# Performance work log

Hardware: AMD Instinct MI355X
Metric: run time of the kernel (lower is better)

Reference implementation:

```python
"""Hybrid streaming-encoder trunk: DEPTH post-norm (DeepNorm) layers, each a single
mixer sub-layer made of three parallel head groups that read the same residual
stream through ONE combined input projection and write through ONE output
projection:
  A  gated linear attention (GLA, low-rank data-dependent decay, chunk-wise state)
  B  differential softmax attention (two maps, learned lambda, per-head RMSNorm)
  C  DSA-style sparse attention: lightweight relu indexer -> top-k key selection ->
     gathered latent (MLA / multi-query form) attention
Every branch output is multiplied by a SiLU gate path of its own width.
All mixing is chunk-causal with CHUNK = 64 (a frame sees its own chunk and all
earlier chunks). No positional encoding.
Inputs : x (BATCH, SEQ, D_MODEL) float32 plus per-layer parameters stacked on a
         leading DEPTH axis.
Output : (BATCH, SEQ, D_MODEL)
"""
import math
import jax, jax.numpy as jnp
from jax import lax

D_MODEL = 4096
BATCH = 1
SEQ = 16384
DEPTH = 4

CHUNK = 64
Q_BLOCK = 128
D_MIX = D_MODEL

GLA_HEADS = 4
GLA_DV = D_MIX // 2 // GLA_HEADS
GLA_DK = GLA_DV // 2
GLA_GATE_RANK = 16
GLA_TAU = 16.0

DIFF_HEADS = 4
DIFF_DV = D_MIX // 4 // DIFF_HEADS
DIFF_DQK = DIFF_DV // 2

SPA_HEADS = 8
SPA_DV = D_MIX // 4 // SPA_HEADS
SPA_LAT = 256
IDX_HEADS = 16
IDX_DIM = 64
IDX_TOPK_MAX = 256

LN_EPS = 1e-5
RMS_EPS = 1e-6

IN_WIDTHS = (
    GLA_HEADS * GLA_DK,
    GLA_HEADS * GLA_DK,
    GLA_HEADS * GLA_DV,
    GLA_GATE_RANK,
    GLA_HEADS * GLA_DV,
    DIFF_HEADS * 2 * DIFF_DQK,
    DIFF_HEADS * 2 * DIFF_DQK,
    DIFF_HEADS * DIFF_DV,
    DIFF_HEADS * DIFF_DV,
    SPA_HEADS * SPA_LAT,
    SPA_LAT,
    IDX_HEADS * IDX_DIM,
    IDX_DIM,
    IDX_HEADS,
    SPA_HEADS * SPA_DV,
)
N_IN = sum(IN_WIDTHS)


def _split_points():
    pts, acc = [], 0
    for w in IN_WIDTHS[:-1]:
        acc += w
        pts.append(acc)
    return pts


def _layernorm(x, g, b):
    xf = x.astype(jnp.float32)
    mu = jnp.mean(xf, axis=-1, keepdims=True)
    var = jnp.mean(jnp.square(xf - mu), axis=-1, keepdims=True)
    y = (xf - mu) * lax.rsqrt(var + LN_EPS) * g.astype(jnp.float32) + b.astype(jnp.float32)
    return y.astype(x.dtype)


def _rmsnorm(x, g):
    xf = x.astype(jnp.float32)
    y = xf * lax.rsqrt(jnp.mean(jnp.square(xf), axis=-1, keepdims=True) + RMS_EPS) * g.astype(jnp.float32)
    return y.astype(x.dtype)


def _to_blocks(t, nb):
    b = t.shape[0]
    return jnp.moveaxis(t.reshape(b, nb, Q_BLOCK, *t.shape[2:]), 1, 0)


def _gla(q, k, v, a_lr, w_gate2, b_gate, norm_g):
    """Chunk-causal GLA: every frame of chunk c reads the gated state after chunk c.
    S_t = diag(alpha_t) S_{t-1} + k_t v_t^T,  alpha_t = sigmoid(x W1 W2 + b)^(1/tau)."""
    f32 = jnp.float32
    bsz, s, _ = q.shape
    nc = s // CHUNK
    shp_k = (bsz, nc, CHUNK, GLA_HEADS, GLA_DK)
    q = q.astype(f32).reshape(shp_k) * (GLA_DK ** -0.5)
    k = k.astype(f32).reshape(shp_k)
    v = v.astype(f32).reshape(bsz, nc, CHUNK, GLA_HEADS, GLA_DV)
    z = (a_lr @ w_gate2 + b_gate).astype(f32)
    log_a = (jax.nn.log_sigmoid(z) / GLA_TAU).reshape(shp_k)
    cum = jnp.cumsum(log_a, axis=2)
    total = cum[:, :, -1]
    k_dec = k * jnp.exp(total[:, :, None] - cum)

    def step(state, inp):
        q_c, k_c, v_c, tot_c = inp
        state = jnp.exp(tot_c)[..., None] * state + jnp.einsum('bchk,bchv->bhkv', k_c, v_c)
        o_c = jnp.einsum('bchk,bhkv->bchv', q_c, state)
        return state, o_c

    xs = (jnp.moveaxis(q, 1, 0), jnp.moveaxis(k_dec, 1, 0), jnp.moveaxis(v, 1, 0), jnp.moveaxis(total, 1, 0))
    s0 = jnp.zeros((bsz, GLA_HEADS, GLA_DK, GLA_DV), f32)
    _, o = lax.scan(step, s0, xs)
    o = jnp.moveaxis(o, 0, 1).reshape(bsz, s, GLA_HEADS, GLA_DV)
    o = _rmsnorm(o, norm_g)
    return o.reshape(bsz, s, GLA_HEADS * GLA_DV)


def _diff_attn(q, k, v, lam_params, norm_g, lam_init):
    """Differential attention with block-causal chunk mask, 128-query blocks."""
    bsz, s, _ = q.shape
    nb = s // Q_BLOCK
    q = q.reshape(bsz, s, DIFF_HEADS, 2, DIFF_DQK)
    k = k.reshape(bsz, s, DIFF_HEADS, 2, DIFF_DQK)
    v = v.reshape(bsz, s, DIFF_HEADS, DIFF_DV)
    lp = lam_params.astype(jnp.float32)
    lam = jnp.exp(jnp.sum(lp[0] * lp[1])) - jnp.exp(jnp.sum(lp[2] * lp[3])) + lam_init
    k_chunk = jnp.arange(s) // CHUNK
    scale = DIFF_DQK ** -0.5

    def block(args):
        q_blk, i = args
        q_chunk = (i * Q_BLOCK + jnp.arange(Q_BLOCK)) // CHUNK
        mask = k_chunk[None, :] <= q_chunk[:, None]
        sc = jnp.einsum('bqhmd,bkhmd->bhmqk', q_blk, k).astype(jnp.float32) * scale
        p = jax.nn.softmax(jnp.where(mask, sc, -jnp.inf), axis=-1)
        a = p[:, :, 0] - lam * p[:, :, 1]
        return jnp.einsum('bhqk,bkhd->bqhd', a.astype(v.dtype), v)

    o = lax.map(block, (_to_blocks(q, nb), jnp.arange(nb)))
    o = jnp.moveaxis(o, 0, 1).reshape(bsz, s, DIFF_HEADS, DIFF_DV)
    o = _rmsnorm(o, norm_g) * (1.0 - lam_init)
    return o.reshape(bsz, s, DIFF_HEADS * DIFF_DV)


def _sparse_attn(q, c_kv, iq, ik, iw, kv_norm_g, ik_ln_g, ik_ln_b, w_uv):
    """Indexer I[t,s] = sum_h w[t,h] relu(q_idx[t,h].k_idx[s]); keep top-k chunk-admissible
    keys per query, gather their latent vectors, multi-query attention in latent space,
    per-head value up-projection."""
    bsz, s, _ = q.shape
    nb = s // Q_BLOCK
    topk = min(IDX_TOPK_MAX, s // 4)
    c = _rmsnorm(c_kv, kv_norm_g)
    ik = _layernorm(ik, ik_ln_g, ik_ln_b)
    q = q.reshape(bsz, s, SPA_HEADS, SPA_LAT)
    iq = iq.reshape(bsz, s, IDX_HEADS, IDX_DIM)
    iw = iw.astype(jnp.float32) * (IDX_HEADS ** -0.5)
    k_chunk = jnp.arange(s) // CHUNK

    def block(args):
        q_blk, iq_blk, iw_blk, i = args
        q_chunk = (i * Q_BLOCK + jnp.arange(Q_BLOCK)) // CHUNK
        admissible = k_chunk[None, :] <= q_chunk[:, None]
        rel = jax.nn.relu(jnp.einsum('bqhd,bsd->bqhs', iq_blk, ik).astype(jnp.float32)) * (IDX_DIM ** -0.5)
        score = jnp.einsum('bqhs,bqh->bqs', rel, iw_blk)
        score = jnp.where(admissible[None], score, -jnp.inf)
        _, idx = lax.top_k(score, topk)
        valid = k_chunk[idx] <= q_chunk[None, :, None]
        c_sel = jax.vmap(lambda cb, ib: cb[ib])(c, idx)
        sc = jnp.einsum('bqhd,bqkd->bqhk', q_blk, c_sel).astype(jnp.float32) * (SPA_LAT ** -0.5)
        p = jax.nn.softmax(jnp.where(valid[:, :, None, :], sc, -jnp.inf), axis=-1).astype(c.dtype)
        o_lat = jnp.einsum('bqhk,bqkd->bqhd', p, c_sel)
        return jnp.einsum('bqhd,hde->bqhe', o_lat, w_uv)

    o = lax.map(block, (_to_blocks(q, nb), _to_blocks(iq, nb), _to_blocks(iw, nb), jnp.arange(nb)))
    o = jnp.moveaxis(o, 0, 1)
    return o.reshape(bsz, s, SPA_HEADS * SPA_DV)


def setup_inputs(seed: int = 0) -> dict:
    key = jax.random.key(seed)
    ks = jax.random.split(key, 16)
    f32 = jnp.float32
    beta = (8.0 * DEPTH) ** -0.25
    nrm = lambda k, shp, sc: jax.random.normal(k, shp, f32) * sc
    return {
        "x": nrm(ks[0], (BATCH, SEQ, D_MODEL), 1.0),
        "w_in": nrm(ks[1], (DEPTH, D_MODEL, N_IN), D_MODEL ** -0.5),
        "w_out": nrm(ks[2], (DEPTH, D_MIX, D_MODEL), beta * D_MIX ** -0.5),
        "gla_w_gate2": nrm(ks[3], (DEPTH, GLA_GATE_RANK, GLA_HEADS * GLA_DK), GLA_GATE_RANK ** -0.5),
        "gla_b_gate": nrm(ks[4], (DEPTH, GLA_HEADS * GLA_DK), 0.1),
        "gla_norm_g": 1.0 + nrm(ks[5], (DEPTH, GLA_DV), 0.02),
        "diff_lambda": nrm(ks[6], (DEPTH, 4, DIFF_DQK), 0.1),
        "diff_norm_g": 1.0 + nrm(ks[7], (DEPTH, DIFF_DV), 0.02),
        "spa_kv_norm_g": 1.0 + nrm(ks[8], (DEPTH, SPA_LAT), 0.02),
        "spa_ik_ln_g": 1.0 + nrm(ks[9], (DEPTH, IDX_DIM), 0.02),
        "spa_ik_ln_b": nrm(ks[10], (DEPTH, IDX_DIM), 0.02),
        "spa_w_uv": nrm(ks[11], (DEPTH, SPA_HEADS, SPA_LAT, SPA_DV), SPA_LAT ** -0.5),
        "post_ln_g": 1.0 + nrm(ks[12], (DEPTH, D_MODEL), 0.02),
        "post_ln_b": nrm(ks[13], (DEPTH, D_MODEL), 0.02),
    }


def reference(x, w_in, w_out, gla_w_gate2, gla_b_gate, gla_norm_g, diff_lambda, diff_norm_g,
              spa_kv_norm_g, spa_ik_ln_g, spa_ik_ln_b, spa_w_uv, post_ln_g, post_ln_b):
    alpha = (2.0 * DEPTH) ** 0.25
    pts = _split_points()
    for l in range(DEPTH):
        h = x @ w_in[l]
        (aq, ak, av, aa, ag, bq, bk, bv, bg, cq, ckv, ciq, cik, ciw, cg) = jnp.split(h, pts, axis=-1)
        o_a = _gla(aq, ak, av, aa, gla_w_gate2[l], gla_b_gate[l], gla_norm_g[l])
        o_a = (o_a.astype(jnp.float32) * jax.nn.silu(ag.astype(jnp.float32))).astype(x.dtype)
        lam_init = 0.8 - 0.6 * math.exp(-0.3 * l)
        o_b = _diff_attn(bq, bk, bv, diff_lambda[l], diff_norm_g[l], lam_init)
        o_b = (o_b.astype(jnp.float32) * jax.nn.silu(bg.astype(jnp.float32))).astype(x.dtype)
        o_c = _sparse_attn(cq, ckv, ciq, cik, ciw, spa_kv_norm_g[l], spa_ik_ln_g[l], spa_ik_ln_b[l], spa_w_uv[l])
        o_c = (o_c.astype(jnp.float32) * jax.nn.silu(cg.astype(jnp.float32))).astype(x.dtype)
        y = jnp.concatenate([o_a, o_b, o_c], axis=-1) @ w_out[l]
        x = _layernorm(alpha * x + y, post_ln_g[l], post_ln_b[l])
    return x
```

## Files before the change

### kernel.hip

```cpp
#include <hip/hip_runtime.h>
#include <cstdio>
#include <cstdint>

#define GAS __attribute__((address_space(1)))
#define LAS __attribute__((address_space(3)))
typedef unsigned short bf16_t;
typedef short s16x4 __attribute__((ext_vector_type(4)));
typedef float f32x16 __attribute__((ext_vector_type(16)));
typedef unsigned u32x2 __attribute__((ext_vector_type(2)));
typedef GAS unsigned gu32;

__device__ __forceinline__ int hw_lane() { int r; asm volatile("v_mbcnt_lo_u32_b32 %0, -1, 0\n\tv_mbcnt_hi_u32_b32 %0, -1, %0" : "=v"(r)); return r; }

constexpr int SEQ = 16384, DM = 4096, DEPTH = 4, NIN = 14688, NPAD = 14848;
constexpr int CHUNK = 64, NCHUNK = SEQ / CHUNK;
constexpr int C_AQ = 0, C_AK = 1024, C_AV = 2048, C_AG = 4096, C_BQ = 6144, C_BK = 7168, C_BV = 8192, C_BG = 9216, C_CQ = 10240,
              C_CKV = 12288, C_CIQ = 12544, C_CG = 13568, C_CIK = 14592, C_AA = 14656, C_CIW = 14672;
__host__ __device__ __forceinline__ int srccol(int n) {
    if (n < 4096) return n;
    if (n < 6144) return n + 16;
    if (n < 13568) return n + 16;
    if (n < 14592) return n + 96;
    if (n < 14656) return n - 1008;
    if (n < 14672) return n - 10560;
// ... 462 lines not shown
typedef __bf16 bf16x2v __attribute__((ext_vector_type(2)));
typedef float f32x2 __attribute__((ext_vector_type(2)));
__device__ __forceinline__ unsigned cvtpk_c(float lo, float hi) { f32x2 v = {lo, hi}; bf16x2v b = __builtin_convertvector(v, bf16x2v); return __builtin_bit_cast(unsigned, b); }
__device__ __forceinline__ float bf2f(unsigned b) { return __uint_as_float(b << 16); }
__device__ __forceinline__ float bflo(unsigned w) { return __uint_as_float(w << 16); }
__device__ __forceinline__ float bfhi(unsigned w) { return __uint_as_float(w & 0xffff0000u); }
__device__ __forceinline__ bf16x8 pack8f(float a0, float a1, float a2, float a3, float a4, float a5, float a6, float a7) {
    u32x4 w = {cvtpk_c(a0, a1), cvtpk_c(a2, a3), cvtpk_c(a4, a5), cvtpk_c(a6, a7)}; return __builtin_bit_cast(bf16x8, w); }
__device__ __forceinline__ float bperm_f(int src_lane, float v) { return __int_as_float(__builtin_amdgcn_ds_bpermute(src_lane << 2, __float_as_int(v))); }
__device__ __forceinline__ float wave_sum(float v) {
    const int ln = hw_lane();
#pragma unroll
    for (int o = 1; o < 64; o <<= 1) v += bperm_f(ln ^ o, v);
    return v;
}
__device__ __forceinline__ float silu(float x) { return x / (1.f + __expf(-x)); }
#define MFMA16(a, b, c) __builtin_amdgcn_mfma_f32_16x16x32_bf16((a), (b), (c), 0, 0, 0)
#define MFMA32(a, b, c) __builtin_amdgcn_mfma_f32_32x32x16_bf16((a), (b), (c), 0, 0, 0)

struct Frame {
    LAS unsigned char* lds;
    volatile LAS unsigned* MISC;
    gu32* ctl;
    unsigned char* ws;
    int wave, vcu, G;
};
#define B_WTIN(F)  ((bf16_t*)((F).ws + WS_WTIN))
#define B_WTOUT(F) ((bf16_t*)((F).ws + WS_WTOUT))
#define B_WUVT(F)  ((bf16_t*)((F).ws + WS_WUVT))
#define B_XB(F)    ((bf16_t*)((F).ws + WS_XB))
// ... 44 lines not shown
    const f32x4* xs = (const f32x4*)x_in;
    for (size_t i = (size_t)gw * 64 + hw_lane(); i < (size_t)SEQ * DM / 8; i += (size_t)NGW * 64) {
        const f32x4 a = xs[2 * i], b = xs[2 * i + 1];
        u32x4 o = {cvtpk_c(a[0], a[1]), cvtpk_c(a[2], a[3]), cvtpk_c(b[0], b[1]), cvtpk_c(b[2], b[3])};
        *(u32x4*)(B_XB(F) + 8 * i) = o;
    }
}

__device__ __forceinline__ void prep_phase(Frame& F, int l, const float* w_gate2, const float* b_gate, const float* kv_g, const float* ik_g, const float* ik_b) {
    int lane_ = hw_lane(); asm volatile("" : "+v"(lane_));
    const int gw = F.vcu * NWAVES + F.wave, NGW = F.G * NWAVES, lane = lane_;
    const bf16_t* H = B_H(F);
    {
        const float* kvg = kv_g + l * 256; const float* ikg = ik_g + l * 64; const float* ikb = ik_b + l * 64;
        const f32x4 g4 = *(const f32x4*)(kvg + 4 * lane); const float g1 = ikg[lane], b1 = ikb[lane];
        for (int t = gw; t < SEQ; t += NGW) {
            const bf16_t* hr = H + (size_t)t * NPAD;
            const u32x2 raw = *(const u32x2*)(hr + C_CKV + 4 * lane);
            const float v0 = bflo(raw.x), v1 = bfhi(raw.x), v2 = bflo(raw.y), v3 = bfhi(raw.y);
            const float ss = wave_sum((v0 * v0 + v1 * v1) + (v2 * v2 + v3 * v3));
            const float rs = rsqrtf(ss * (1.f / 256.f) + 1e-6f);
            u32x2 o; o.x = cvtpk_c(v0 * rs * g4[0], v1 * rs * g4[1]); o.y = cvtpk_c(v2 * rs * g4[2], v3 * rs * g4[3]);
            *(u32x2*)(B_CN(F) + (size_t)t * 256 + 4 * lane) = o;
            const float x = bf2f(hr[C_CIK + lane]);
            const float mu = wave_sum(x) * (1.f / 64.f); const float d = x - mu;
            const float var = wave_sum(d * d) * (1.f / 64.f);
            const float y = d * rsqrtf(var + 1e-5f) * g1 + b1;
            B_IKN(F)[(size_t)t * 64 + lane] = (bf16_t)(cvtpk_c(y, 0.f) & 0xffffu);
        }
    }
    {
        LAS float* aas = (LAS float*)(F.lds + F.wave * 16384);
        const float* W2 = w_gate2 + (size_t)l * 16 * 1024; const float* BG = b_gate + (size_t)l * 1024;
        for (int u = gw; u < NCHUNK * 16; u += NGW) {
            const int c = u >> 4, dk = (u & 15) * 64 + lane;
            { const bf16_t* ap = H + (size_t)(64 * c + lane) * NPAD + C_AA;
              const bf16x8 a0 = *(const bf16x8*)ap, a1 = *(const bf16x8*)(ap + 8);
#pragma unroll
              for (int j = 0; j < 8; ++j) { aas[lane * 16 + j] = bf2f((unsigned short)a0[j]); aas[lane * 16 + 8 + j] = bf2f((unsigned short)a1[j]); } }
            float w2[16];
#pragma unroll
            for (int r = 0; r < 16; ++r) w2[r] = W2[r * 1024 + dk];
            const float bgv = BG[dk];
            LDS_WAIT();
            float total = 0.f;
            for (int t = 0; t < 64; ++t) {
                float z = bgv;
#pragma unroll
                for (int r = 0; r < 16; ++r) z += aas[t * 16 + r] * w2[r];
                total += (fminf(z, 0.f) - log1pf(expf(-fabsf(z)))) * (1.f / 16.f);
            }
            B_DEC(F)[(size_t)c * 1024 + dk] = expf(total);
            float run = 0.f;
            for (int t8 = 0; t8 < 8; ++t8) {
                float kd[8];
#pragma unroll
                for (int j = 0; j < 8; ++j) { const int t = 8 * t8 + j;
                    float z = bgv;
#pragma unroll
                    for (int r = 0; r < 16; ++r) z += aas[t * 16 + r] * w2[r];
                    run += (fminf(z, 0.f) - log1pf(expf(-fabsf(z)))) * (1.f / 16.f);
                    kd[j] = bf2f(H[(size_t)(64 * c + t) * NPAD + C_AK + dk]) * expf(total - run); }
                *(bf16x8*)(B_KDT(F) + ((size_t)c * 1024 + dk) * 64 + 8 * t8) = pack8f(kd[0], kd[1], kd[2], kd[3], kd[4], kd[5], kd[6], kd[7]);
            }
            LDS_WAIT();
        }
    }
    for (int u = gw; u < NCHUNK * 32; u += NGW) {
        const int c = u >> 5, dv = (u & 31) * 64 + lane;
#pragma unroll
        for (int t8 = 0; t8 < 8; ++t8) {
            unsigned short v[8];
#pragma unroll
            for (int j = 0; j < 8; ++j) v[j] = H[(size_t)(64 * c + 8 * t8 + j) * NPAD + C_AV + dv];
            u32x4 o = {(unsigned)v[0] | ((unsigned)v[1] << 16), (unsigned)v[2] | ((unsigned)v[3] << 16), (unsigned)v[4] | ((unsigned)v[5] << 16), (unsigned)v[6] | ((unsigned)v[7] << 16)};
            *(u32x4*)(B_VT(F) + ((size_t)c * 2048 + dv) * 64 + 8 * t8) = o;
        }
    }
}

__device__ __forceinline__ void post_phase(Frame& F, int l, float lam_init, const float* gla_g, const float* dlam, const float* diff_g) {
    int lane_ = hw_lane(); asm volatile("" : "+v"(lane_));
    const int gw = F.vcu * NWAVES + F.wave, NGW = F.G * NWAVES, lane = lane_;
    float lam;
    { const float* lp = dlam + (size_t)l * 512;
      const float p0 = lp[lane] * lp[128 + lane] + lp[64 + lane] * lp[192 + lane];
      const float p1 = lp[256 + lane] * lp[384 + lane] + lp[320 + lane] * lp[448 + lane];
      lam = expf(wave_sum(p0)) - expf(wave_sum(p1)) + lam_init; }
    { const float* g = gla_g + (size_t)l * 512;
      const f32x4 ga = *(const f32x4*)(g + 8 * lane), gb = *(const f32x4*)(g + 8 * lane + 4);
      for (int u = gw; u < SEQ * 4; u += NGW) {
          const int t = u >> 2, hd = u & 3;
          const float* src = B_OA(F) + (size_t)t * 2048 + hd * 512 + 8 * lane;
          const f32x4 a = *(const f32x4*)src, b = *(const f32x4*)(src + 4);
          const float ss = wave_sum((a[0] * a[0] + a[1] * a[1]) + (a[2] * a[2] + a[3] * a[3]) + (b[0] * b[0] + b[1] * b[1]) + (b[2] * b[2] + b[3] * b[3]));
          const float rs = rsqrtf(ss * (1.f / 512.f) + 1e-6f);
          const u32x4 gr = *(const u32x4*)(B_H(F) + (size_t)t * NPAD + C_AG + hd * 512 + 8 * lane);
          u32x4 o;
          o.x = cvtpk_c(a[0] * rs * ga[0] * silu(bflo(gr.x)), a[1] * rs * ga[1] * silu(bfhi(gr.x)));
          o.y = cvtpk_c(a[2] * rs * ga[2] * silu(bflo(gr.y)), a[3] * rs * ga[3] * silu(bfhi(gr.y)));
          o.z = cvtpk_c(b[0] * rs * gb[0] * silu(bflo(gr.z)), b[1] * rs * gb[1] * silu(bfhi(gr.z)));
          o.w = cvtpk_c(b[2] * rs * gb[2] * silu(bflo(gr.w)), b[3] * rs * gb[3] * silu(bfhi(gr.w)));
          *(u32x4*)(B_O(F) + (size_t)t * DM + hd * 512 + 8 * lane) = o;
      } }
    { const float* g = diff_g + (size_t)l * 256;
      const f32x4 g4 = *(const f32x4*)(g + 4 * lane); const float post = 1.f - lam_init;
      for (int u = gw; u < SEQ * 4; u += NGW) {
          const int t = u >> 2, hd = u & 3;
          const float* src = B_OD(F) + (size_t)t * 2048 + hd * 512 + 4 * lane;
          const f32x4 a0 = *(const f32x4*)src, a1 = *(const f32x4*)(src + 256);
          const f32x4 d = a0 - a1 * lam;
          const float ss = wave_sum((d[0] * d[0] + d[1] * d[1]) + (d[2] * d[2] + d[3] * d[3]));
          const float rs = rsqrtf(ss * (1.f / 256.f) + 1e-6f) * post;
          const u32x2 gr = *(const u32x2*)(B_H(F) + (size_t)t * NPAD + C_BG + hd * 256 + 4 * lane);
          u32x2 o;
          o.x = cvtpk_c(d[0] * rs * g4[0] * silu(bflo(gr.x)), d[1] * rs * g4[1] * silu(bfhi(gr.x)));
          o.y = cvtpk_c(d[2] * rs * g4[2] * silu(bflo(gr.y)), d[3] * rs * g4[3] * silu(bfhi(gr.y)));
          *(u32x2*)(B_O(F) + (size_t)t * DM + 2048 + hd * 256 + 4 * lane) = o;
      } }
}

__device__ __forceinline__ void ln_phase(Frame& F, int l, const float* ln_g, const float* ln_b, float* outp, bool dry) {
    int lane_ = hw_lane(); asm volatile("" : "+v"(lane_));
    const int gw = F.vcu * NWAVES + F.wave, NGW = F.G * NWAVES, lane = lane_;
    const float* g = ln_g + (size_t)l * DM; const float* b = ln_b + (size_t)l * DM;
    float* dst = dry ? B_OA(F) : ((l == DEPTH - 1) ? outp : B_XF(F));
    for (int t = gw; t < SEQ; t += NGW) {
        const f32x4* xr = (const f32x4*)(B_XF(F) + (size_t)t * DM) + lane;
        f32x4 v[16]; float s = 0.f;
#pragma unroll
        for (int j = 0; j < 16; ++j) { v[j] = xr[64 * j]; s += (v[j][0] + v[j][1]) + (v[j][2] + v[j][3]); }
        const float mean = wave_sum(s) * (1.f / DM); float s2 = 0.f;
#pragma unroll
// ... 77 lines not shown
            f32x4 acc = (f32x4){0.f, 0.f, 0.f, 0.f};
#pragma unroll
            for (int s = 0; s < 8; ++s) { const u32x4 aw = {ql[s].x, ql[s].y, qh[s].x, qh[s].y}; acc = MFMA16(__builtin_bit_cast(bf16x8, aw), sb[s], acc); }
            float* op = o_l + (size_t)(64 * c + 16 * tt) * 2048;
#pragma unroll
            for (int r = 0; r < 4; ++r) op[(size_t)r * 2048] = acc[r] * 0.0625f;
        }
        __syncthreads();
        if (c + 1 < NCHUNK) GLA_WRITE();
    }
#undef GLA_LOAD
#undef GLA_WRITE
}
__device__ __forceinline__ unsigned f2key(float s) { const unsigned b = __float_as_uint(s); return b ^ ((b >> 31) ? 0xFFFFFFFFu : 0x80000000u); }
__device__ __forceinline__ unsigned half_of(unsigned long long b, int hh) { return hh ? (unsigned)(b >> 32) : (unsigned)b; }
template <bool EXACT, int NB>
__device__ __forceinline__ void compact256(LAS unsigned* cv, LAS unsigned* ci, int& cnt, unsigned& thr, int lane32, int hh) {
    unsigned k[16], id[16];
#pragma unroll
    for (int i = 0; i < 16; ++i) { const int e = lane32 + 32 * i; const unsigned v = cv[e]; id[i] = ci[e]; k[i] = (e < cnt) ? v : 0u; }
    unsigned T = 0u;
    for (int b = 31; b >= 32 - NB; --b) {
        const unsigned cand = T | (1u << b); int clo = 0, chi = 0;
#pragma unroll
        for (int i = 0; i < 16; ++i) { const unsigned long long m = __ballot(k[i] >= cand); clo += __popc((unsigned)m); chi += __popc((unsigned)(m >> 32)); }
        if ((hh ? chi : clo) >= 256) T = cand;
    }
    int rties = 0;
    if (EXACT) { int glo = 0, ghi = 0;
#pragma unroll
        for (int i = 0; i < 16; ++i) { const unsigned long long m = __ballot(k[i] > T); glo += __popc((unsigned)m); ghi += __popc((unsigned)(m >> 32)); }
        rties = 256 - (hh ? ghi : glo); }
    const unsigned ltm = (1u << lane32) - 1u;
    int kept = 0, tieseen = 0;
#pragma unroll
    for (int i = 0; i < 16; ++i) {
        bool keep;
        if (EXACT) { const bool gt = k[i] > T, eq = (k[i] == T) && (T != 0u);
            const unsigned meq = half_of(__ballot(eq), hh);
            const int trank = tieseen + __popc(meq & ltm);
            keep = gt || (eq && trank < rties); tieseen += __popc(meq); }
        else keep = (k[i] >= T) && (k[i] != 0u);
        const unsigned mk = half_of(__ballot(keep), hh);
        const int pos = kept + __popc(mk & ltm);
        if (keep) { cv[pos] = k[i]; ci[pos] = id[i]; }
        kept += __popc(mk);
    }
    cnt = kept; thr = EXACT ? T : (T ? T - 1u : 0u);
}
__device__ __forceinline__ int goff(int row, int ch) { return 512 * row + 16 * ((ch & 16) | ((ch & 15) ^ (((row & 3) << 2) | ((row >> 2) & 3)))); }

#ifndef SP_REPF
#define SP_REPF 1
#endif
#ifndef SP_REPB
#define SP_REPB 1
#endif
#ifndef SP_REPK
#define SP_REPK 1
#endif
#ifndef SP_REPX
#define SP_REPX 1
#endif
constexpr int SP_CAND = 0, SP_OL = 65536, SP_SEL = 131072, SP_END = SP_SEL + 8192;
static_assert(SP_END <= MISC_OFF, "sparse LDS map");
__device__ __forceinline__ void sparse_unit(Frame& F, int l, int unit) {
    int tid_ = (F.wave * 64 + hw_lane()); asm volatile("" : "+v"(tid_));
    const int tid = tid_, lane = tid & 63, wave = F.wave, r32 = lane & 31, hh = lane >> 5, c16 = lane & 15, g = lane >> 4;
    const int t0 = 16 * unit, tq0 = t0 + 2 * wave;
    const int N = 64 * ((t0 >> 6) + 1), nkb = N >> 5, ntile = (nkb + 7) >> 3;
    LAS unsigned char* reg = F.lds + SP_CAND + wave * 8192;
    LAS unsigned* cv = (LAS unsigned*)(reg + hh * 2048);
    LAS unsigned* ci = (LAS unsigned*)(reg + 4096 + hh * 2048);
    LAS unsigned short* sel = (LAS unsigned short*)(F.lds + SP_SEL + wave * 1024);
    const bf16_t* H = B_H(F);
    int cnt = 0;
    {
        const int qq = (r32 >> 2) & 1, hd = (r32 & 3) + 4 * (r32 >> 3);
        bf16x8 A[4];
#pragma unroll
        for (int s = 0; s < 4; ++s) A[s] = *(const bf16x8*)(H + (size_t)(tq0 + qq) * NPAD + C_CIQ + hd * 64 + 16 * s + 8 * hh);
        float wv[16];
        { const bf16_t* wp = H + (size_t)(tq0 + hh) * NPAD + C_CIW;
          const bf16x8 w0 = *(const bf16x8*)wp, w1 = *(const bf16x8*)(wp + 8);
#pragma unroll
          for (int j = 0; j < 8; ++j) { wv[j] = bf2f((unsigned short)w0[j]) * 0.03125f; wv[8 + j] = bf2f((unsigned short)w1[j]) * 0.03125f; } }
        unsigned thr = 0u;
        const unsigned ltm = (1u << r32) - 1u;
        const bf16_t* kg = B_IKN(F) + (size_t)tid * 8;
        const int kw = SP_OL + (tid >> 3) * 128 + (((tid & 7) ^ ((tid >> 4) & 7)) * 16);
        int brd[4];
#pragma unroll
        for (int s = 0; s < 4; ++s) brd[s] = SP_OL + r32 * 128 + (((2 * s + hh) ^ ((r32 >> 1) & 7)) * 16);
        u32x4 stgA[4], stgB[4];
#define SP_KLOAD(st_, t_) do { _Pragma("unroll") for (int i = 0; i < 4; ++i) st_[i] = *(const u32x4*)(kg + (size_t)(t_) * 256 * 64 + i * 4096); } while (0)
#define SP_KWRITE(st_, b_) do { _Pragma("unroll") for (int i = 0; i < 4; ++i) *(LAS u32x4*)(F.lds + (b_) * 32768 + kw + i * 8192) = st_[i]; } while (0)
#define SP_TILE(tile_, b_) do {                                                                                                                  \
            { const bool full_ = __any(cnt > 384); if (lane == 0) F.MISC[16 + (b_) * 8 + wave] = full_ ? 1u : 0u; }                              \
            for (int rb_ = 0; rb_ < SP_REPB; ++rb_) __syncthreads();                                                                             \
            bool squeeze_ = __any(F.MISC[16 + (b_) * 8 + (lane & 7)] != 0u);                                                                     \
            const int nb_ = (nkb - 8 * (tile_)) < 8 ? (nkb - 8 * (tile_)) : 8;                                                                   \
            LAS unsigned char* tb_ = F.lds + (b_) * 32768;                                                                                       \
            for (int kb = 0; kb < nb_; kb += 2) {                                                                                                \
                if (squeeze_ || __any(cnt > 448)) { squeeze_ = false;                                                                            \
                    for (int rc_ = 0; rc_ < SP_REPK; ++rc_) compact256<false, 14>(cv, ci, cnt, thr, r32, hh);                                    \
                    if (__any(cnt > 400)) compact256<true, 32>(cv, ci, cnt, thr, r32, hh); }                                                     \
                float sc0 = 0.f, sc1 = 0.f;                                                                                                      \
                for (int rx_ = 0; rx_ < SP_REPX; ++rx_) {                                                                                        \
                bf16x8 B0[4], B1[4];                                                                                                             \
                _Pragma("unroll") for (int s = 0; s < 4; ++s) { B0[s] = *(const LAS bf16x8*)(tb_ + brd[s] + kb * 4096); B1[s] = *(const LAS bf16x8*)(tb_ + brd[s] + kb * 4096 + 4096); } \
                asm volatile("" : "+v"(B0[0]), "+v"(B0[1]), "+v"(B0[2]), "+v"(B0[3]), "+v"(B1[0]), "+v"(B1[1]), "+v"(B1[2]), "+v"(B1[3]));      \
                f32x16 acc0 = {}, acc1 = {};                                                                                                     \
                _Pragma("unroll") for (int s = 0; s < 4; ++s) { acc0 = MFMA32(A[s], B0[s], acc0); acc1 = MFMA32(A[s], B1[s], acc1); }            \
                { f32x2 s0_ = {0.f, 0.f}, s1_ = {0.f, 0.f};                                                                                      \
                _Pragma("unroll") for (int j = 0; j < 16; j += 2) { const int a0 = __float_as_int(acc0[j]), a1 = __float_as_int(acc0[j + 1]), b0 = __float_as_int(acc1[j]), b1 = __float_as_int(acc1[j + 1]); \
                    const f32x2 r0_ = {__int_as_float(a0 > 0 ? a0 : 0), __int_as_float(a1 > 0 ? a1 : 0)}, r1_ = {__int_as_float(b0 > 0 ? b0 : 0), __int_as_float(b1 > 0 ? b1 : 0)}; \
                    const f32x2 w_ = {wv[j], wv[j + 1]};                                                                                         \
                    s0_ = __builtin_elementwise_fma(r0_, w_, s0_); s1_ = __builtin_elementwise_fma(r1_, w_, s1_); }                               \
                sc0 = s0_[0] + s0_[1]; sc1 = s1_[0] + s1_[1]; }                                                                                  \
                asm volatile("" : "+v"(sc0), "+v"(sc1)); }                                                                                       \
                const unsigned key0 = f2key(sc0), key1 = f2key(sc1);                                                                             \
                const bool f0 = key0 > thr, f1 = key1 > thr;                                                                                     \
                const unsigned m0 = half_of(__ballot(f0), hh), m1 = half_of(__ballot(f1), hh);                                                   \
                const int pos0 = cnt + __popc(m0 & ltm), pos1 = cnt + __popc(m0) + __popc(m1 & ltm);                                             \
                if (f0) { cv[pos0] = key0; ci[pos0] = (unsigned)(256 * (tile_) + 32 * kb + r32); }                                               \
                if (f1) { cv[pos1] = key1; ci[pos1] = (unsigned)(256 * (tile_) + 32 * kb + 32 + r32); }                                          \
                cnt += __popc(m0) + __popc(m1);                                                                                                  \
            } } while (0)
        SP_KLOAD(stgA, 0);
        SP_KWRITE(stgA, 0);
        __builtin_amdgcn_s_waitcnt(0x0F70);
        if (ntile > 1) SP_KLOAD(stgB, 1);
        for (int tile = 0; tile < ntile; tile += 2) {
            if (tile + 2 < ntile) SP_KLOAD(stgA, tile + 2);
            SP_TILE(tile, 0);
            if (tile + 1 >= ntile) break;
            SP_KWRITE(stgB, 1);
            if (tile + 3 < ntile) SP_KLOAD(stgB, tile + 3);
            SP_TILE(tile + 1, 1);
            if (tile + 2 < ntile) SP_KWRITE(stgA, 0);
        }
#undef SP_TILE
#undef SP_KLOAD
#undef SP_KWRITE
        for (int rf_ = 0; rf_ < SP_REPF; ++rf_) if (rf_ || __any(cnt > 256)) compact256<true, 32>(cv, ci, cnt, thr, r32, hh);
#pragma unroll
        for (int i = 0; i < 8; ++i) { const int e = r32 + 32 * i; if (e < cnt) sel[hh * 256 + e] = (unsigned short)ci[e]; }
    }
    LDS_WAIT();
    __syncthreads();
    const int ns0 = __builtin_amdgcn_readlane(cnt, 0), ns1 = __builtin_amdgcn_readlane(cnt, 32);
    const int q4 = c16 >> 2, p4 = c16 & 3;
    const int trx = (q4 << 2) | g;
    const unsigned gb = (unsigned)(uintptr_t)reg;
    unsigned tra[8];
#pragma unroll
    for (int c = 0; c < 8; ++c) tra[c] = gb + 512 * (4 * g + q4) + 8 * (p4 & 1) + 16 * ((2 * c + (p4 >> 1)) ^ trx);
    LAS unsigned short* ol = (LAS unsigned short*)(F.lds + SP_OL + wave * 8192);
#pragma unroll 1
    for (int qi = 0; qi < 2; ++qi) {
        const int tq = tq0 + qi, ns = qi ? ns1 : ns0;
        bf16x8 qf[8];
// ... 86 lines not shown
#pragma unroll
                for (int s = 0; s < 8; ++s) acc = MFMA16(A[s], b[n][s], acc);
#pragma unroll
                for (int r = 0; r < 4; ++r) { const int t = t0 + 4 * g + r; const int col = hd * 128 + 16 * (4 * n4 + n) + c16;
                    const float gt = bf2f(H[(size_t)t * NPAD + C_CG + col]);
                    B_O(F)[(size_t)t * DM + 3072 + col] = (bf16_t)(cvtpk_c(acc[r] * silu(gt), 0.f) & 0xffffu); }
            }
        }
    }
}
__device__ __forceinline__ dattn::BlockRef dattn_ref(const bf16_t* H, float* OD, int id) {
    dattn::BlockRef r; const int qb = 63 - (id >> 4), ph = id & 15, hd = ph >> 2, mp = (ph >> 1) & 1, e = ph & 1;
    r.Q = H + (size_t)(qb * 256) * NPAD + C_BQ + hd * 256 + mp * 128; r.K = H + C_BK + hd * 256 + mp * 128; r.V = H + C_BV + hd * 256 + e * 128;
    r.O = OD + (size_t)(qb * 256) * 2048 + hd * 512 + mp * 256 + e * 128; r.P0 = qb * 256; return r;
}
#ifndef REPA
#define REPA 1
#endif
#ifndef REPB
#define REPB 1
#endif
#ifndef REPC
#define REPC 1
#endif
#ifndef REPG1
#define REPG1 1
#endif
#ifndef REPS
#define REPS 1
#endif
// ... 29 lines not shown
    extern __shared__ __attribute__((aligned(16))) unsigned char lds[];
    Frame F;
    F.lds = (LAS unsigned char*)lds;
    F.MISC = (volatile LAS unsigned*)(F.lds + MISC_OFF);
    F.wave = __builtin_amdgcn_readfirstlane((int)threadIdx.x >> 6);
    F.G = gridDim.x; { const int bx = blockIdx.x; F.vcu = (F.G % 8 == 0) ? (bx % 8) * (F.G / 8) + bx / 8 : bx; }
    F.ws = args.ws;
    F.ctl = (gu32*)(args.ws + WS_CTL);
    if (threadIdx.x < 128) ((LAS unsigned*)(F.lds + MISC_OFF))[threadIdx.x] = 0u;
    __syncthreads();
    XcdBarrier bar = xcd_barrier_post((unsigned*)(F.ctl + CW_BAR), F.MISC + 0);
#ifndef PMASK
#define PMASK 0x7f
#endif
#define IN(k) true
#define SEAM(k) do { if ((k) + 1 < NPHASE) { XcdBarrier b2_ = bar; unsigned xx_ = b2_.x; asm volatile("" : "+s"(xx_)); b2_.x = xx_; xcd_barrier(b2_); } } while (0)
    if ((PMASK & 1) && IN(0)) { p0_prologue(F, args.in[0], args.in[1], args.in[2], args.in[11]); SEAM(0); }
    for (int l = 0; l < DEPTH; ++l) {
        const int pb = 1 + 6 * l;
        const float lam_init = 0.8f - 0.6f * expf(-0.3f * (float)l);
        if ((PMASK & 2) && IN(pb + 0)) {
            pg8::Gemm g{B_XB(F), B_WTIN(F) + (size_t)l * NPAD * DM, SEQ, NPAD, DM}; pg8::StaticOrder S; S.init(SEQ, NPAD, F.G, (int)blockIdx.x);
            pg8::EpiBf16Plain E{B_H(F), NPAD};
            for (int rep = 0; rep < REPG1; ++rep) pg8::gemm_phase<pg8::EpiBf16Plain, pg8::StaticOrder, true, true>(F.lds, g, S, E, F.wave);
            SEAM(pb + 0);
        }
        if ((PMASK & 4) && IN(pb + 1)) { for (int rep = 0; rep < REPS; ++rep) prep_phase(F, l, args.in[3], args.in[4], args.in[8], args.in[9], args.in[10]); SEAM(pb + 1); }
        if ((PMASK & 8) && IN(pb + 2)) { mix_phase(F, l); SEAM(pb + 2); }
        if ((PMASK & 16) && IN(pb + 3)) { for (int rep = 0; rep < REPS; ++rep) post_phase(F, l, lam_init, args.in[5], args.in[6], args.in[7]); SEAM(pb + 3); }
        if ((PMASK & 32) && IN(pb + 4)) {
            pg8::Gemm g{B_O(F), B_WTOUT(F) + (size_t)l * DM * DM, SEQ, DM, DM}; pg8::StaticOrder S; S.init(SEQ, DM, F.G, (int)blockIdx.x);
// ... 41 lines not shown
```

Measured before the change: 19.65 ms.

## Batch wave reductions, cache decay logits, and pack top-k index into key

Several independent micro-optimizations. Row norms in the prep and post phases now process two rows per wave and interleave their butterfly reductions. The GLA decay logits are computed once into a register array instead of twice, using fast exp/log intrinsics. The V transpose moves two columns per lane with 32-bit loads. The sparse top-k selection packs the key index into the low 14 bits of the score key, which drops the separate index array, enlarges candidate buffers and changes the compaction thresholds. The trade-offs are higher register pressure, lower precision in score ordering and softplus, and a different tie-breaking rule.

```diff
diff --git a/kernel.hip b/kernel.hip
--- a/kernel.hip
+++ b/kernel.hip
@@ -500,6 +500,11 @@
     for (int o = 1; o < 64; o <<= 1) v += bperm_f(ln ^ o, v);
     return v;
 }
+__device__ __forceinline__ void wave_sum2(float& a, float& b) {
+    const int ln = hw_lane();
+#pragma unroll
+    for (int o = 1; o < 64; o <<= 1) { const float ta = bperm_f(ln ^ o, a), tb = bperm_f(ln ^ o, b); a += ta; b += tb; }
+}
 __device__ __forceinline__ float silu(float x) { return x / (1.f + __expf(-x)); }
 #define MFMA16(a, b, c) __builtin_amdgcn_mfma_f32_16x16x32_bf16((a), (b), (c), 0, 0, 0)
 #define MFMA32(a, b, c) __builtin_amdgcn_mfma_f32_32x32x16_bf16((a), (b), (c), 0, 0, 0)
@@ -574,19 +579,27 @@
     {
         const float* kvg = kv_g + l * 256; const float* ikg = ik_g + l * 64; const float* ikb = ik_b + l * 64;
         const f32x4 g4 = *(const f32x4*)(kvg + 4 * lane); const float g1 = ikg[lane], b1 = ikb[lane];
-        for (int t = gw; t < SEQ; t += NGW) {
-            const bf16_t* hr = H + (size_t)t * NPAD;
-            const u32x2 raw = *(const u32x2*)(hr + C_CKV + 4 * lane);
-            const float v0 = bflo(raw.x), v1 = bfhi(raw.x), v2 = bflo(raw.y), v3 = bfhi(raw.y);
-            const float ss = wave_sum((v0 * v0 + v1 * v1) + (v2 * v2 + v3 * v3));
-            const float rs = rsqrtf(ss * (1.f / 256.f) + 1e-6f);
-            u32x2 o; o.x = cvtpk_c(v0 * rs * g4[0], v1 * rs * g4[1]); o.y = cvtpk_c(v2 * rs * g4[2], v3 * rs * g4[3]);
-            *(u32x2*)(B_CN(F) + (size_t)t * 256 + 4 * lane) = o;
-            const float x = bf2f(hr[C_CIK + lane]);
-            const float mu = wave_sum(x) * (1.f / 64.f); const float d = x - mu;
-            const float var = wave_sum(d * d) * (1.f / 64.f);
-            const float y = d * rsqrtf(var + 1e-5f) * g1 + b1;
-            B_IKN(F)[(size_t)t * 64 + lane] = (bf16_t)(cvtpk_c(y, 0.f) & 0xffffu);
+        for (int t0 = gw; t0 < SEQ; t0 += 2 * NGW) {
+            float v[2][4], x[2], ss[2];
+#pragma unroll
+            for (int k = 0; k < 2; ++k) { const bf16_t* hr = H + (size_t)(t0 + k * NGW) * NPAD;
+                const u32x2 raw = *(const u32x2*)(hr + C_CKV + 4 * lane);
+                v[k][0] = bflo(raw.x); v[k][1] = bfhi(raw.x); v[k][2] = bflo(raw.y); v[k][3] = bfhi(raw.y);
+                x[k] = bf2f(hr[C_CIK + lane]);
+                ss[k] = (v[k][0] * v[k][0] + v[k][1] * v[k][1]) + (v[k][2] * v[k][2] + v[k][3] * v[k][3]); }
+            float mu[2] = {x[0], x[1]};
+            wave_sum2(ss[0], ss[1]); wave_sum2(mu[0], mu[1]);
+            float dv[2], var[2];
+#pragma unroll
+            for (int k = 0; k < 2; ++k) { dv[k] = x[k] - mu[k] * (1.f / 64.f); var[k] = dv[k] * dv[k]; }
+            wave_sum2(var[0], var[1]);
+#pragma unroll
+            for (int k = 0; k < 2; ++k) { const int t = t0 + k * NGW;
+                const float rs = rsqrtf(ss[k] * (1.f / 256.f) + 1e-6f);
+                u32x2 o; o.x = cvtpk_c(v[k][0] * rs * g4[0], v[k][1] * rs * g4[1]); o.y = cvtpk_c(v[k][2] * rs * g4[2], v[k][3] * rs * g4[3]);
+                *(u32x2*)(B_CN(F) + (size_t)t * 256 + 4 * lane) = o;
+                const float y = dv[k] * rsqrtf(var[k] * (1.f / 64.f) + 1e-5f) * g1 + b1;
+                B_IKN(F)[(size_t)t * 64 + lane] = (bf16_t)(cvtpk_c(y, 0.f) & 0xffffu); }
         }
     }
     {
@@ -603,38 +616,40 @@
             for (int r = 0; r < 16; ++r) w2[r] = W2[r * 1024 + dk];
             const float bgv = BG[dk];
             LDS_WAIT();
-            float total = 0.f;
+            float la[64]; float total = 0.f;
+#pragma unroll
             for (int t = 0; t < 64; ++t) {
                 float z = bgv;
 #pragma unroll
                 for (int r = 0; r < 16; ++r) z += aas[t * 16 + r] * w2[r];
-                total += (fminf(z, 0.f) - log1pf(expf(-fabsf(z)))) * (1.f / 16.f);
+                la[t] = (fminf(z, 0.f) - __logf(1.f + __expf(-fabsf(z)))) * (1.f / 16.f);
+                total += la[t];
             }
-            B_DEC(F)[(size_t)c * 1024 + dk] = expf(total);
+            B_DEC(F)[(size_t)c * 1024 + dk] = __expf(total);
             float run = 0.f;
+#pragma unroll
             for (int t8 = 0; t8 < 8; ++t8) {
                 float kd[8];
 #pragma unroll
                 for (int j = 0; j < 8; ++j) { const int t = 8 * t8 + j;
-                    float z = bgv;
-#pragma unroll
-                    for (int r = 0; r < 16; ++r) z += aas[t * 16 + r] * w2[r];
-                    run += (fminf(z, 0.f) - log1pf(expf(-fabsf(z)))) * (1.f / 16.f);
-                    kd[j] = bf2f(H[(size_t)(64 * c + t) * NPAD + C_AK + dk]) * expf(total - run); }
+                    run += la[t];
+                    kd[j] = bf2f(H[(size_t)(64 * c + t) * NPAD + C_AK + dk]) * __expf(total - run); }
                 *(bf16x8*)(B_KDT(F) + ((size_t)c * 1024 + dk) * 64 + 8 * t8) = pack8f(kd[0], kd[1], kd[2], kd[3], kd[4], kd[5], kd[6], kd[7]);
             }
             LDS_WAIT();
         }
     }
-    for (int u = gw; u < NCHUNK * 32; u += NGW) {
-        const int c = u >> 5, dv = (u & 31) * 64 + lane;
+    for (int u = gw; u < NCHUNK * 16; u += NGW) {
+        const int c = u >> 4, dv = (u & 15) * 128 + 2 * lane;
 #pragma unroll
         for (int t8 = 0; t8 < 8; ++t8) {
-            unsigned short v[8];
-#pragma unroll
-            for (int j = 0; j < 8; ++j) v[j] = H[(size_t)(64 * c + 8 * t8 + j) * NPAD + C_AV + dv];
-            u32x4 o = {(unsigned)v[0] | ((unsigned)v[1] << 16), (unsigned)v[2] | ((unsigned)v[3] << 16), (unsigned)v[4] | ((unsigned)v[5] << 16), (unsigned)v[6] | ((unsigned)v[7] << 16)};
-            *(u32x4*)(B_VT(F) + ((size_t)c * 2048 + dv) * 64 + 8 * t8) = o;
+            unsigned w[8];
+#pragma unroll
+            for (int j = 0; j < 8; ++j) w[j] = *(const unsigned*)(H + (size_t)(64 * c + 8 * t8 + j) * NPAD + C_AV + dv);
+            u32x4 lo = {(w[0] & 0xffffu) | (w[1] << 16), (w[2] & 0xffffu) | (w[3] << 16), (w[4] & 0xffffu) | (w[5] << 16), (w[6] & 0xffffu) | (w[7] << 16)};
+            u32x4 hi = {(w[0] >> 16) | (w[1] & 0xffff0000u), (w[2] >> 16) | (w[3] & 0xffff0000u), (w[4] >> 16) | (w[5] & 0xffff0000u), (w[6] >> 16) | (w[7] & 0xffff0000u)};
+            *(u32x4*)(B_VT(F) + ((size_t)c * 2048 + dv) * 64 + 8 * t8) = lo;
+            *(u32x4*)(B_VT(F) + ((size_t)c * 2048 + dv + 1) * 64 + 8 * t8) = hi;
         }
     }
 }
@@ -649,34 +664,44 @@
       lam = expf(wave_sum(p0)) - expf(wave_sum(p1)) + lam_init; }
     { const float* g = gla_g + (size_t)l * 512;
       const f32x4 ga = *(const f32x4*)(g + 8 * lane), gb = *(const f32x4*)(g + 8 * lane + 4);
-      for (int u = gw; u < SEQ * 4; u += NGW) {
-          const int t = u >> 2, hd = u & 3;
-          const float* src = B_OA(F) + (size_t)t * 2048 + hd * 512 + 8 * lane;
-          const f32x4 a = *(const f32x4*)src, b = *(const f32x4*)(src + 4);
-          const float ss = wave_sum((a[0] * a[0] + a[1] * a[1]) + (a[2] * a[2] + a[3] * a[3]) + (b[0] * b[0] + b[1] * b[1]) + (b[2] * b[2] + b[3] * b[3]));
-          const float rs = rsqrtf(ss * (1.f / 512.f) + 1e-6f);
-          const u32x4 gr = *(const u32x4*)(B_H(F) + (size_t)t * NPAD + C_AG + hd * 512 + 8 * lane);
-          u32x4 o;
-          o.x = cvtpk_c(a[0] * rs * ga[0] * silu(bflo(gr.x)), a[1] * rs * ga[1] * silu(bfhi(gr.x)));
-          o.y = cvtpk_c(a[2] * rs * ga[2] * silu(bflo(gr.y)), a[3] * rs * ga[3] * silu(bfhi(gr.y)));
-          o.z = cvtpk_c(b[0] * rs * gb[0] * silu(bflo(gr.z)), b[1] * rs * gb[1] * silu(bfhi(gr.z)));
-          o.w = cvtpk_c(b[2] * rs * gb[2] * silu(bflo(gr.w)), b[3] * rs * gb[3] * silu(bfhi(gr.w)));
-          *(u32x4*)(B_O(F) + (size_t)t * DM + hd * 512 + 8 * lane) = o;
+      for (int u0 = gw; u0 < SEQ * 4; u0 += 2 * NGW) {
+          f32x4 a[2], b[2]; u32x4 gr[2]; float ss[2];
+#pragma unroll
+          for (int k = 0; k < 2; ++k) { const int u = u0 + k * NGW, t = u >> 2, hd = u & 3;
+              const float* src = B_OA(F) + (size_t)t * 2048 + hd * 512 + 8 * lane;
+              a[k] = *(const f32x4*)src; b[k] = *(const f32x4*)(src + 4);
+              gr[k] = *(const u32x4*)(B_H(F) + (size_t)t * NPAD + C_AG + hd * 512 + 8 * lane);
+              ss[k] = (a[k][0] * a[k][0] + a[k][1] * a[k][1]) + (a[k][2] * a[k][2] + a[k][3] * a[k][3]) + (b[k][0] * b[k][0] + b[k][1] * b[k][1]) + (b[k][2] * b[k][2] + b[k][3] * b[k][3]); }
+          wave_sum2(ss[0], ss[1]);
+#pragma unroll
+          for (int k = 0; k < 2; ++k) { const int u = u0 + k * NGW, t = u >> 2, hd = u & 3;
+              const float rs = rsqrtf(ss[k] * (1.f / 512.f) + 1e-6f);
+              u32x4 o;
+              o.x = cvtpk_c(a[k][0] * rs * ga[0] * silu(bflo(gr[k].x)), a[k][1] * rs * ga[1] * silu(bfhi(gr[k].x)));
+              o.y = cvtpk_c(a[k][2] * rs * ga[2] * silu(bflo(gr[k].y)), a[k][3] * rs * ga[3] * silu(bfhi(gr[k].y)));
+              o.z = cvtpk_c(b[k][0] * rs * gb[0] * silu(bflo(gr[k].z)), b[k][1] * rs * gb[1] * silu(bfhi(gr[k].z)));
+              o.w = cvtpk_c(b[k][2] * rs * gb[2] * silu(bflo(gr[k].w)), b[k][3] * rs * gb[3] * silu(bfhi(gr[k].w)));
+              *(u32x4*)(B_O(F) + (size_t)t * DM + hd * 512 + 8 * lane) = o; }
       } }
     { const float* g = diff_g + (size_t)l * 256;
       const f32x4 g4 = *(const f32x4*)(g + 4 * lane); const float post = 1.f - lam_init;
-      for (int u = gw; u < SEQ * 4; u += NGW) {
-          const int t = u >> 2, hd = u & 3;
-          const float* src = B_OD(F) + (size_t)t * 2048 + hd * 512 + 4 * lane;
-          const f32x4 a0 = *(const f32x4*)src, a1 = *(const f32x4*)(src + 256);
-          const f32x4 d = a0 - a1 * lam;
-          const float ss = wave_sum((d[0] * d[0] + d[1] * d[1]) + (d[2] * d[2] + d[3] * d[3]));
-          const float rs = rsqrtf(ss * (1.f / 256.f) + 1e-6f) * post;
-          const u32x2 gr = *(const u32x2*)(B_H(F) + (size_t)t * NPAD + C_BG + hd * 256 + 4 * lane);
-          u32x2 o;
-          o.x = cvtpk_c(d[0] * rs * g4[0] * silu(bflo(gr.x)), d[1] * rs * g4[1] * silu(bfhi(gr.x)));
-          o.y = cvtpk_c(d[2] * rs * g4[2] * silu(bflo(gr.y)), d[3] * rs * g4[3] * silu(bfhi(gr.y)));
-          *(u32x2*)(B_O(F) + (size_t)t * DM + 2048 + hd * 256 + 4 * lane) = o;
+      for (int u0 = gw; u0 < SEQ * 4; u0 += 2 * NGW) {
+          f32x4 d[2]; u32x2 gr[2]; float ss[2];
+#pragma unroll
+          for (int k = 0; k < 2; ++k) { const int u = u0 + k * NGW, t = u >> 2, hd = u & 3;
+              const float* src = B_OD(F) + (size_t)t * 2048 + hd * 512 + 4 * lane;
+              const f32x4 a0 = *(const f32x4*)src, a1 = *(const f32x4*)(src + 256);
+              gr[k] = *(const u32x2*)(B_H(F) + (size_t)t * NPAD + C_BG + hd * 256 + 4 * lane);
+              d[k] = a0 - a1 * lam;
+              ss[k] = (d[k][0] * d[k][0] + d[k][1] * d[k][1]) + (d[k][2] * d[k][2] + d[k][3] * d[k][3]); }
+          wave_sum2(ss[0], ss[1]);
+#pragma unroll
+          for (int k = 0; k < 2; ++k) { const int u = u0 + k * NGW, t = u >> 2, hd = u & 3;
+              const float rs = rsqrtf(ss[k] * (1.f / 256.f) + 1e-6f) * post;
+              u32x2 o;
+              o.x = cvtpk_c(d[k][0] * rs * g4[0] * silu(bflo(gr[k].x)), d[k][1] * rs * g4[1] * silu(bfhi(gr[k].x)));
+              o.y = cvtpk_c(d[k][2] * rs * g4[2] * silu(bflo(gr[k].y)), d[k][3] * rs * g4[3] * silu(bfhi(gr[k].y)));
+              *(u32x2*)(B_O(F) + (size_t)t * DM + 2048 + hd * 256 + 4 * lane) = o; }
       } }
 }
 
@@ -784,39 +809,30 @@
 }
 __device__ __forceinline__ unsigned f2key(float s) { const unsigned b = __float_as_uint(s); return b ^ ((b >> 31) ? 0xFFFFFFFFu : 0x80000000u); }
 __device__ __forceinline__ unsigned half_of(unsigned long long b, int hh) { return hh ? (unsigned)(b >> 32) : (unsigned)b; }
-template <bool EXACT, int NB>
-__device__ __forceinline__ void compact256(LAS unsigned* cv, LAS unsigned* ci, int& cnt, unsigned& thr, int lane32, int hh) {
-    unsigned k[16], id[16];
-#pragma unroll
-    for (int i = 0; i < 16; ++i) { const int e = lane32 + 32 * i; const unsigned v = cv[e]; id[i] = ci[e]; k[i] = (e < cnt) ? v : 0u; }
+template <int EPL, int NB>
+__device__ __forceinline__ void compactK(LAS unsigned* cv, int& cnt, unsigned& thr, int lane32, int hh) {
+    unsigned k[EPL];
+#pragma unroll
+    for (int i = 0; i < EPL; ++i) { const int e = lane32 + 32 * i; const unsigned v = cv[e]; k[i] = (e < cnt) ? v : 0u; }
     unsigned T = 0u;
     for (int b = 31; b >= 32 - NB; --b) {
         const unsigned cand = T | (1u << b); int clo = 0, chi = 0;
 #pragma unroll
-        for (int i = 0; i < 16; ++i) { const unsigned long long m = __ballot(k[i] >= cand); clo += __popc((unsigned)m); chi += __popc((unsigned)(m >> 32)); }
+        for (int i = 0; i < EPL; ++i) { const unsigned long long m = __ballot(k[i] >= cand); clo += __popc((unsigned)m); chi += __popc((unsigned)(m >> 32)); }
         if ((hh ? chi : clo) >= 256) T = cand;
-    }
-    int rties = 0;
-    if (EXACT) { int glo = 0, ghi = 0;
-#pragma unroll
-        for (int i = 0; i < 16; ++i) { const unsigned long long m = __ballot(k[i] > T); glo += __popc((unsigned)m); ghi += __popc((unsigned)(m >> 32)); }
-        rties = 256 - (hh ? ghi : glo); }
+        if (NB == 32 && clo == 256 && chi == 256) break;
+    }
     const unsigned ltm = (1u << lane32) - 1u;
-    int kept = 0, tieseen = 0;
-#pragma unroll
-    for (int i = 0; i < 16; ++i) {
-        bool keep;
-        if (EXACT) { const bool gt = k[i] > T, eq = (k[i] == T) && (T != 0u);
-            const unsigned meq = half_of(__ballot(eq), hh);
-            const int trank = tieseen + __popc(meq & ltm);
-            keep = gt || (eq && trank < rties); tieseen += __popc(meq); }
-        else keep = (k[i] >= T) && (k[i] != 0u);
+    int kept = 0;
+#pragma unroll
+    for (int i = 0; i < EPL; ++i) {
+        const bool keep = (k[i] >= T) && (k[i] != 0u);
         const unsigned mk = half_of(__ballot(keep), hh);
         const int pos = kept + __popc(mk & ltm);
-        if (keep) { cv[pos] = k[i]; ci[pos] = id[i]; }
+        if (keep) cv[pos] = k[i];
         kept += __popc(mk);
     }
-    cnt = kept; thr = EXACT ? T : (T ? T - 1u : 0u);
+    cnt = kept; thr = (NB == 32) ? T : (T ? T - 1u : 0u);
 }
 __device__ __forceinline__ int goff(int row, int ch) { return 512 * row + 16 * ((ch & 16) | ((ch & 15) ^ (((row & 3) << 2) | ((row >> 2) & 3)))); }
 
@@ -840,8 +856,7 @@
     const int t0 = 16 * unit, tq0 = t0 + 2 * wave;
     const int N = 64 * ((t0 >> 6) + 1), nkb = N >> 5, ntile = (nkb + 7) >> 3;
     LAS unsigned char* reg = F.lds + SP_CAND + wave * 8192;
-    LAS unsigned* cv = (LAS unsigned*)(reg + hh * 2048);
-    LAS unsigned* ci = (LAS unsigned*)(reg + 4096 + hh * 2048);
+    LAS unsigned* cv = (LAS unsigned*)(reg + hh * 4096);
     LAS unsigned short* sel = (LAS unsigned short*)(F.lds + SP_SEL + wave * 1024);
     const bf16_t* H = B_H(F);
     int cnt = 0;
@@ -866,15 +881,15 @@
 #define SP_KLOAD(st_, t_) do { _Pragma("unroll") for (int i = 0; i < 4; ++i) st_[i] = *(const u32x4*)(kg + (size_t)(t_) * 256 * 64 + i * 4096); } while (0)
 #define SP_KWRITE(st_, b_) do { _Pragma("unroll") for (int i = 0; i < 4; ++i) *(LAS u32x4*)(F.lds + (b_) * 32768 + kw + i * 8192) = st_[i]; } while (0)
 #define SP_TILE(tile_, b_) do {                                                                                                                  \
-            { const bool full_ = __any(cnt > 384); if (lane == 0) F.MISC[16 + (b_) * 8 + wave] = full_ ? 1u : 0u; }                              \
+            { const bool full_ = __any(cnt > 640); if (lane == 0) F.MISC[16 + (b_) * 8 + wave] = full_ ? 1u : 0u; }                              \
             for (int rb_ = 0; rb_ < SP_REPB; ++rb_) __syncthreads();                                                                             \
             bool squeeze_ = __any(F.MISC[16 + (b_) * 8 + (lane & 7)] != 0u);                                                                     \
             const int nb_ = (nkb - 8 * (tile_)) < 8 ? (nkb - 8 * (tile_)) : 8;                                                                   \
             LAS unsigned char* tb_ = F.lds + (b_) * 32768;                                                                                       \
             for (int kb = 0; kb < nb_; kb += 2) {                                                                                                \
-                if (squeeze_ || __any(cnt > 448)) { squeeze_ = false;                                                                            \
-                    for (int rc_ = 0; rc_ < SP_REPK; ++rc_) compact256<false, 14>(cv, ci, cnt, thr, r32, hh);                                    \
-                    if (__any(cnt > 400)) compact256<true, 32>(cv, ci, cnt, thr, r32, hh); }                                                     \
+                if (squeeze_ || __any(cnt > 960)) { squeeze_ = false;                                                                            \
+                    for (int rc_ = 0; rc_ < SP_REPK; ++rc_) compactK<32, 14>(cv, cnt, thr, r32, hh);                                             \
+                    if (__any(cnt > 800)) compactK<32, 32>(cv, cnt, thr, r32, hh); }                                                             \
                 float sc0 = 0.f, sc1 = 0.f;                                                                                                      \
                 for (int rx_ = 0; rx_ < SP_REPX; ++rx_) {                                                                                        \
                 bf16x8 B0[4], B1[4];                                                                                                             \
@@ -889,12 +904,13 @@
                     s0_ = __builtin_elementwise_fma(r0_, w_, s0_); s1_ = __builtin_elementwise_fma(r1_, w_, s1_); }                               \
                 sc0 = s0_[0] + s0_[1]; sc1 = s1_[0] + s1_[1]; }                                                                                  \
                 asm volatile("" : "+v"(sc0), "+v"(sc1)); }                                                                                       \
-                const unsigned key0 = f2key(sc0), key1 = f2key(sc1);                                                                             \
+                const unsigned ib_ = 16383u - (unsigned)(256 * (tile_) + 32 * kb + r32);                                                         \
+                const unsigned key0 = (f2key(sc0) & 0xFFFFC000u) | ib_, key1 = (f2key(sc1) & 0xFFFFC000u) | (ib_ - 32u);                         \
                 const bool f0 = key0 > thr, f1 = key1 > thr;                                                                                     \
                 const unsigned m0 = half_of(__ballot(f0), hh), m1 = half_of(__ballot(f1), hh);                                                   \
                 const int pos0 = cnt + __popc(m0 & ltm), pos1 = cnt + __popc(m0) + __popc(m1 & ltm);                                             \
-                if (f0) { cv[pos0] = key0; ci[pos0] = (unsigned)(256 * (tile_) + 32 * kb + r32); }                                               \
-                if (f1) { cv[pos1] = key1; ci[pos1] = (unsigned)(256 * (tile_) + 32 * kb + 32 + r32); }                                          \
+                if (f0) cv[pos0] = key0;                                                                                                         \
+                if (f1) cv[pos1] = key1;                                                                                                         \
                 cnt += __popc(m0) + __popc(m1);                                                                                                  \
             } } while (0)
         SP_KLOAD(stgA, 0);
@@ -913,9 +929,12 @@
 #undef SP_TILE
 #undef SP_KLOAD
 #undef SP_KWRITE
-        for (int rf_ = 0; rf_ < SP_REPF; ++rf_) if (rf_ || __any(cnt > 256)) compact256<true, 32>(cv, ci, cnt, thr, r32, hh);
-#pragma unroll
-        for (int i = 0; i < 8; ++i) { const int e = r32 + 32 * i; if (e < cnt) sel[hh * 256 + e] = (unsigned short)ci[e]; }
+        if (__any(cnt > 256)) {
+            compactK<32, 14>(cv, cnt, thr, r32, hh);
+            if (__any(cnt > 512)) compactK<32, 32>(cv, cnt, thr, r32, hh); else compactK<16, 32>(cv, cnt, thr, r32, hh);
+        }
+#pragma unroll
+        for (int i = 0; i < 8; ++i) { const int e = r32 + 32 * i; if (e < cnt) sel[hh * 256 + e] = (unsigned short)(16383u - (cv[e] & 0x3FFFu)); }
     }
     LDS_WAIT();
     __syncthreads();
@@ -1032,6 +1051,9 @@
     r.Q = H + (size_t)(qb * 256) * NPAD + C_BQ + hd * 256 + mp * 128; r.K = H + C_BK + hd * 256 + mp * 128; r.V = H + C_BV + hd * 256 + e * 128;
     r.O = OD + (size_t)(qb * 256) * 2048 + hd * 512 + mp * 256 + e * 128; r.P0 = qb * 256; return r;
 }
+#ifndef REPBAR
+#define REPBAR 1
+#endif
 #ifndef REPA
 #define REPA 1
 #endif
@@ -1091,7 +1113,7 @@
 #define PMASK 0x7f
 #endif
 #define IN(k) true
-#define SEAM(k) do { if ((k) + 1 < NPHASE) { XcdBarrier b2_ = bar; unsigned xx_ = b2_.x; asm volatile("" : "+s"(xx_)); b2_.x = xx_; xcd_barrier(b2_); } } while (0)
+#define SEAM(k) do { if ((k) + 1 < NPHASE) { XcdBarrier b2_ = bar; unsigned xx_ = b2_.x; asm volatile("" : "+s"(xx_)); b2_.x = xx_; for (int rb_ = 0; rb_ < REPBAR; ++rb_) xcd_barrier(b2_); } } while (0)
     if ((PMASK & 1) && IN(0)) { p0_prologue(F, args.in[0], args.in[1], args.in[2], args.in[11]); SEAM(0); }
     for (int l = 0; l < DEPTH; ++l) {
         const int pb = 1 + 6 * l;
```

After: 19.34 ms. No clear change (-1.6%).
